# Kernel tuning notes

Hardware: AMD Instinct MI355X
Metric: run time of the kernel (lower is better)

Reference implementation:

```python
import math
import jax, jax.numpy as jnp
from jax import lax
import numpy as np

D_MODEL = 1024
BATCH = 8
SEQ = 4096
DEPTH = 2

PLE_DIM = 256
D_FF = 2816
RMS_EPS = 1e-6
N_NORMS = 8

A_GROUPS = 4
A_WIDTH = 256
A_GROUP_DIM = A_WIDTH // A_GROUPS
A_CHUNK = 128

B_GROUPS = 4
B_WIDTH = 256
B_GROUP_DIM = B_WIDTH // B_GROUPS
CONV_W = 4
LRU_C = 8.0

C_HEADS = 8
C_KV_GROUPS = 2
C_HPG = C_HEADS // C_KV_GROUPS
HEAD_DIM = 64
C_WIDTH = C_HEADS * HEAD_DIM
KV_W = C_KV_GROUPS * HEAD_DIM
CMP_LEN = 32
CMP_STRIDE = 16
CMP_HIDDEN = 128
SEL_LEN = 64
SEL_TOP = 16
WINDOW = 512
Q_BLOCK = 64
FORCE_SCORE = 1e4
NEG = -1e30

N_BUCKETS = 32
MAX_DISTANCE = 1024

D_MIX = A_WIDTH + B_WIDTH + C_WIDTH
IN_SPLITS = (A_WIDTH, A_WIDTH, B_WIDTH, B_WIDTH, C_WIDTH, KV_W, KV_W, KV_W, KV_W, KV_W, KV_W, C_HEADS, C_HEADS, C_HEADS)
N_IN = 2 * A_WIDTH + 2 * B_WIDTH + C_WIDTH + 6 * KV_W + 3 * C_HEADS


def rmsnorm(x, g):
    xf = x.astype(jnp.float32)
    y = xf * lax.rsqrt(jnp.mean(xf * xf, axis=-1, keepdims=True) + RMS_EPS)
    return (y * g.astype(jnp.float32)).astype(x.dtype)


def swiglu(x, wg, wu, wd):
    return (jax.nn.silu(x @ wg) * (x @ wu)) @ wd


def t5_bucket(dist):
    n = jnp.maximum(dist, 0)
    max_exact = N_BUCKETS // 2
    nf = jnp.maximum(n, max_exact).astype(jnp.float32)
    large = max_exact + (jnp.log(nf / max_exact) / math.log(MAX_DISTANCE / max_exact)
                         * (N_BUCKETS - max_exact)).astype(jnp.int32)
    large = jnp.minimum(large, N_BUCKETS - 1)
    return jnp.where(n < max_exact, n, large)


def spatial_gating(u, v, norm_g, w_s, b_s):
    bn, s, _ = u.shape
    nc = s // A_CHUNK
    v = rmsnorm(v, norm_g).reshape(bn, nc, A_CHUNK, A_GROUPS, A_GROUP_DIM)
    w = jnp.where(jnp.tril(jnp.ones((A_CHUNK, A_CHUNK), bool)), w_s, 0)
    mixed = jnp.einsum('gts,bcsgd->bctgd', w, v) + b_s.T[None, None, :, :, None]
    return u * mixed.reshape(bn, s, A_WIDTH)


def rg_lru_block(xb, gate, conv_w, conv_b, wa, ba, wx, bx, lam):
    bn, s, w = xb.shape
    xp = jnp.pad(xb, ((0, 0), (CONV_W - 1, 0), (0, 0)))
    xc = sum(xp[:, k:k + s] * conv_w[k] for k in range(CONV_W)) + conv_b
    xg = xc.reshape(bn, s, B_GROUPS, B_GROUP_DIM)
    r = jax.nn.sigmoid(jnp.einsum('bsgi,gij->bsgj', xg, wa).reshape(bn, s, w) + ba)
    i = jax.nn.sigmoid(jnp.einsum('bsgi,gij->bsgj', xg, wx).reshape(bn, s, w) + bx)
    log_a = -LRU_C * r.astype(jnp.float32) * jax.nn.softplus(-lam.astype(jnp.float32))
    a = jnp.exp(log_a)
    b_in = jnp.sqrt(-jnp.expm1(2.0 * log_a)) * (i * xc).astype(jnp.float32)

    def combine(left, right):
        a1, b1 = left
        a2, b2 = right
        return a1 * a2, a2 * b1 + b2

    _, hs = lax.associative_scan(combine, (a, b_in), axis=1)
    return hs.astype(xb.dtype) * jax.nn.gelu(gate)


def compress(k, pos, w1, b1, w2, b2):
    bn, s, g, d = k.shape
    n_cmp = (s - CMP_LEN) // CMP_STRIDE + 1
    idx = jnp.arange(n_cmp)[:, None] * CMP_STRIDE + jnp.arange(CMP_LEN)[None, :]
    blk = k[:, idx] + pos[None, None, :, None, :]
    blk = jnp.moveaxis(blk, 3, 2).reshape(bn, n_cmp, g, CMP_LEN * d)
    return jax.nn.gelu(blk @ w1 + b1) @ w2 + b2


def nsa(q, kc_raw, vc_raw, ks, vs, kw, vw, gc, gs, gw, rel_bias, cmp_pos, cmp_w1, cmp_b1, cmp_w2, cmp_b2):
    bn, s = q.shape[:2]
    G, R, D = C_KV_GROUPS, C_HPG, HEAD_DIM
    n_cmp = (s - CMP_LEN) // CMP_STRIDE + 1
    n_sel = s // SEL_LEN
    top = min(SEL_TOP, n_sel)
    nq = s // Q_BLOCK
    scale = HEAD_DIM ** -0.5

    kc = compress(kc_raw, cmp_pos[0], cmp_w1[0], cmp_b1[0], cmp_w2[0], cmp_b2[0])
    vc = compress(vc_raw, cmp_pos[1], cmp_w1[1], cmp_b1[1], cmp_w2[1], cmp_b2[1])
    cs = jnp.arange(n_cmp) * CMP_STRIDE
    cmp_end = cs + CMP_LEN - 1
    ss = jnp.arange(n_sel) * SEL_LEN
    overlap = jnp.clip(jnp.minimum(cs[:, None] + CMP_LEN, ss[None] + SEL_LEN)
                       - jnp.maximum(cs[:, None], ss[None]), 0, None).astype(jnp.float32) / CMP_LEN
    ks_blk = ks.reshape(bn, n_sel, SEL_LEN, G, D).transpose(0, 3, 1, 2, 4)
    vs_blk = vs.reshape(bn, n_sel, SEL_LEN, G, D).transpose(0, 3, 1, 2, 4)
    kw_pad = jnp.pad(kw, ((0, 0), (WINDOW, 0), (0, 0), (0, 0)))
    vw_pad = jnp.pad(vw, ((0, 0), (WINDOW, 0), (0, 0), (0, 0)))
    rb_heads = rel_bias.astype(jnp.float32).reshape(N_BUCKETS, G, R)
    rb_grp = rb_heads.transpose(1, 0, 2)
    bi = jnp.arange(bn)[:, None, None, None]
    gi = jnp.arange(G)[None, None, :, None]
    gi5 = jnp.arange(G)[None, None, :, None, None]
    j_sel = jnp.arange(n_sel)

    def block_fn(args):
        c, qc = args
        t = c * Q_BLOCK + jnp.arange(Q_BLOCK)
        d_c = t[:, None] - cmp_end[None]
        ok_c = d_c >= 0
        lg = (jnp.einsum('btgrd,bngd->bgrtn', qc, kc).astype(jnp.float32) * scale
              + rb_heads[t5_bucket(d_c)].transpose(2, 3, 0, 1))
        p_c = jax.nn.softmax(jnp.where(ok_c, lg, NEG), axis=-1) * ok_c
        o_c = jnp.einsum('bgrtn,bngd->btgrd', p_c.astype(vc.dtype), vc)
        imp = jnp.einsum('bgrtn,nj->btgj', p_c, overlap)
        blk_t = (t // SEL_LEN)[None, :, None, None]
        forced = (j_sel == 0) | (j_sel == blk_t) | (j_sel == blk_t - 1)
        score = jnp.where(j_sel <= blk_t, jnp.where(forced, FORCE_SCORE, imp), -1.0)
        top_v, top_i = lax.top_k(score, top)
        kg = ks_blk[bi, gi, top_i]
        vg = vs_blk[bi, gi, top_i]
        tok = top_i[..., None] * SEL_LEN + jnp.arange(SEL_LEN)
        d_s = t[None, :, None, None, None] - tok
        ok_s = (d_s >= 0) & (top_v >= 0.0)[..., None]
        bias_s = jnp.moveaxis(rb_grp[gi5, t5_bucket(d_s)], -1, 3)
        lg = jnp.einsum('btgrd,btgkld->btgrkl', qc, kg).astype(jnp.float32) * scale + bias_s
        lg = jnp.where(ok_s[:, :, :, None], lg, NEG)
        p_s = jax.nn.softmax(lg.reshape(bn, Q_BLOCK, G, R, top * SEL_LEN), axis=-1).reshape(lg.shape)
        o_s = jnp.einsum('btgrkl,btgkld->btgrd', p_s.astype(vg.dtype), vg)
        kwc = lax.dynamic_slice_in_dim(kw_pad, c * Q_BLOCK, Q_BLOCK + WINDOW, axis=1)
        vwc = lax.dynamic_slice_in_dim(vw_pad, c * Q_BLOCK, Q_BLOCK + WINDOW, axis=1)
        spos = c * Q_BLOCK - WINDOW + jnp.arange(Q_BLOCK + WINDOW)
        d_w = t[:, None] - spos[None]
        ok_w = (d_w >= 0) & (d_w < WINDOW) & (spos[None] >= 0)
        lg = (jnp.einsum('btgrd,bsgd->bgrts', qc, kwc).astype(jnp.float32) * scale
              + rb_heads[t5_bucket(d_w)].transpose(2, 3, 0, 1))
        p_w = jax.nn.softmax(jnp.where(ok_w, lg, NEG), axis=-1)
        o_w = jnp.einsum('bgrts,bsgd->btgrd', p_w.astype(vwc.dtype), vwc)
        return o_c, o_s, o_w

    q_blocks = jnp.moveaxis(q.reshape(bn, nq, Q_BLOCK, G, R, D), 1, 0)
    o_c, o_s, o_w = lax.map(block_fn, (jnp.arange(nq), q_blocks))

    def unblock(o):
        return jnp.moveaxis(o, 0, 1).reshape(bn, s, C_HEADS, D)

    out = (jax.nn.sigmoid(gc)[..., None] * unblock(o_c)
           + jax.nn.sigmoid(gs)[..., None] * unblock(o_s)
           + jax.nn.sigmoid(gw)[..., None] * unblock(o_w))
    return out.reshape(bn, s, C_WIDTH)


def setup_inputs(seed: int = 0) -> dict:
    key = jax.random.key(seed)
    ks = jax.random.split(key, 26)
    L = DEPTH

    def nrm(k, shape, scale):
        return jax.random.normal(k, shape, jnp.float32) * scale

    lam_u = jax.random.uniform(ks[17], (L, B_WIDTH), jnp.float32, 0.9, 0.999)
    lam_s = lam_u ** (1.0 / LRU_C)
    return {
        "x": nrm(ks[0], (BATCH, SEQ, D_MODEL), 1.0),
        "p": nrm(ks[1], (L, BATCH, SEQ, PLE_DIM), 1.0),
        "rel_bias": nrm(ks[2], (N_BUCKETS, C_HEADS), 0.2),
        "norm_g": 1.0 + nrm(ks[3], (L, N_NORMS, D_MODEL), 0.05),
        "ffn_w_gate": nrm(ks[4], (L, 2, D_MODEL, D_FF), D_MODEL ** -0.5),
        "ffn_w_up": nrm(ks[5], (L, 2, D_MODEL, D_FF), D_MODEL ** -0.5),
        "ffn_w_down": nrm(ks[6], (L, 2, D_FF, D_MODEL), D_FF ** -0.5),
        "w_in": nrm(ks[7], (L, D_MODEL, N_IN), D_MODEL ** -0.5),
        "w_out": nrm(ks[8], (L, D_MIX, D_MODEL), D_MIX ** -0.5),
        "sgu_norm_g": 1.0 + nrm(ks[9], (L, A_WIDTH), 0.05),
        "sgu_w": nrm(ks[10], (L, A_GROUPS, A_CHUNK, A_CHUNK), A_CHUNK ** -0.5),
        "sgu_b": 1.0 + nrm(ks[11], (L, A_GROUPS, A_CHUNK), 0.1),
        "conv_w": nrm(ks[12], (L, CONV_W, B_WIDTH), CONV_W ** -0.5),
        "conv_b": nrm(ks[13], (L, B_WIDTH), 0.01),
        "lru_wa": nrm(ks[14], (L, B_GROUPS, B_GROUP_DIM, B_GROUP_DIM), B_GROUP_DIM ** -0.5),
        "lru_ba": nrm(ks[15], (L, B_WIDTH), 0.01),
        "lru_wx": nrm(ks[16], (L, B_GROUPS, B_GROUP_DIM, B_GROUP_DIM), B_GROUP_DIM ** -0.5),
        "lru_bx": nrm(ks[18], (L, B_WIDTH), 0.01),
        "lru_lambda": jnp.log(lam_s) - jnp.log1p(-lam_s),
        "cmp_pos": nrm(ks[19], (L, 2, CMP_LEN, HEAD_DIM), 0.02),
        "cmp_w1": nrm(ks[20], (L, 2, CMP_LEN * HEAD_DIM, CMP_HIDDEN), (CMP_LEN * HEAD_DIM) ** -0.5),
        "cmp_b1": nrm(ks[21], (L, 2, CMP_HIDDEN), 0.01),
        "cmp_w2": nrm(ks[22], (L, 2, CMP_HIDDEN, HEAD_DIM), CMP_HIDDEN ** -0.5),
        "cmp_b2": nrm(ks[23], (L, 2, HEAD_DIM), 0.01),
        "ple_w_gate": nrm(ks[24], (L, D_MODEL, D_MODEL), D_MODEL ** -0.5),
        "ple_w_proj": nrm(ks[25], (L, PLE_DIM, D_MODEL), PLE_DIM ** -0.5),
    }


def reference(x, p, rel_bias, norm_g, ffn_w_gate, ffn_w_up, ffn_w_down, w_in, w_out,
              sgu_norm_g, sgu_w, sgu_b, conv_w, conv_b, lru_wa, lru_ba, lru_wx, lru_bx, lru_lambda,
              cmp_pos, cmp_w1, cmp_b1, cmp_w2, cmp_b2, ple_w_gate, ple_w_proj):
    bn, s, _ = x.shape
    split_points = np.cumsum(IN_SPLITS)[:-1].tolist()
    h = x
    for i in range(DEPTH):
        g = norm_g[i]
        f = swiglu(rmsnorm(h, g[0]), ffn_w_gate[i, 0], ffn_w_up[i, 0], ffn_w_down[i, 0])
        h = h + 0.5 * rmsnorm(f, g[1])
# ... rest of the reference not shown
```

## Files before the change

### kernel.hip

```cpp
#include <hip/hip_runtime.h>
#include <hip/hip_cooperative_groups.h>
#include <cstdint>
#include <cstdio>
namespace cg = cooperative_groups;

#ifndef MK_FUSED
#define MK_FUSED 1
#endif

typedef unsigned short bf16_t;
typedef short bf16x8 __attribute__((ext_vector_type(8)));
typedef short bf16x4 __attribute__((ext_vector_type(4)));
typedef float f32x4 __attribute__((ext_vector_type(4)));
typedef unsigned long long u64;
typedef unsigned u32x4 __attribute__((ext_vector_type(4)));
typedef unsigned u32x2 __attribute__((ext_vector_type(2)));

constexpr int M_TOK = 32768, DM = 1024, DFF = 2816, NGU = 5632, NIN = 2328, LDZ = 2560, SEQ = 4096;
constexpr int NPHASE = 27;
constexpr int ZC_AU = 0, ZC_AV = 256, ZC_BX = 512, ZC_BG = 768, ZC_Q = 1024, ZC_KC = 1536, ZC_VC = 1664, ZC_KS = 1792, ZC_VS = 1920,
              ZC_KW = 2048, ZC_VW = 2176, ZC_GC = 2304, ZC_GS = 2312, ZC_GW = 2320;

constexpr size_t SZ_WGU = (size_t)NGU * 1024 * 2, SZ_WD = (size_t)1024 * DFF * 2, SZ_WIN = (size_t)LDZ * 1024 * 2, SZ_SQ = (size_t)1024 * 1024 * 2,
                 SZ_WPP = (size_t)1024 * 256 * 2, SZ_CW1 = (size_t)128 * 2048 * 2;
constexpr size_t OFF_WGU = 0;
constexpr size_t OFF_WD = OFF_WGU + 4 * SZ_WGU;
constexpr size_t OFF_WIN = OFF_WD + 4 * SZ_WD;
constexpr size_t OFF_WOUT = OFF_WIN + 2 * SZ_WIN;
constexpr size_t OFF_WPG = OFF_WOUT + 2 * SZ_SQ;
constexpr size_t OFF_WPP = OFF_WPG + 2 * SZ_SQ;
constexpr size_t OFF_CW1 = OFF_WPP + 2 * SZ_WPP;
constexpr size_t OFF_CB1 = OFF_CW1 + 4 * SZ_CW1;
constexpr size_t OFF_SGUW = OFF_CB1 + 4096;
constexpr size_t OFF_WAT = OFF_SGUW + 2 * 4 * 128 * 128 * 2;
constexpr size_t OFF_WXT = OFF_WAT + 2 * 4 * 64 * 64 * 2;
constexpr size_t OFF_PBF = OFF_WXT + 2 * 4 * 64 * 64 * 2;
constexpr size_t OFF_A = OFF_PBF + (size_t)2 * M_TOK * 256 * 2;
constexpr size_t OFF_BIG = OFF_A + (size_t)M_TOK * 1024 * 2;
constexpr size_t OFF_F = OFF_BIG + (size_t)M_TOK * DFF * 2;
constexpr size_t OFF_KC = OFF_F + (size_t)M_TOK * 1024 * 4;
constexpr size_t OFF_CARRY = OFF_KC + (size_t)2 * 8 * 2 * 256 * 64 * 2;
constexpr size_t OFF_BAR = OFF_CARRY + (size_t)2 * 8 * 4 * 64 * 64 * 4;
constexpr size_t WS_NEED = OFF_BAR + 16384;

struct Params {
  const float *x, *p, *rel_bias, *norm_g, *ffn_wg, *ffn_wu, *ffn_wd, *w_in, *w_out, *sgu_ng, *sgu_w, *sgu_b, *conv_w, *conv_b,
      *lru_wa, *lru_ba, *lru_wx, *lru_bx, *lru_lam, *cmp_pos, *cmp_w1, *cmp_b1, *cmp_w2, *cmp_b2, *ple_wg, *ple_wp;
  float* out;
  char* ws;
};

__device__ __forceinline__ int opaque_tid() { int t; asm volatile("v_mov_b32 %0, %1" : "=v"(t) : "v"(threadIdx.x)); return t; }
#define TIDX opaque_tid()
#define HTID (opaque_tid() & 255)
#define HBLK (opaque_tid() >> 8)
__device__ __forceinline__ float bf2f(bf16_t v) { return __uint_as_float(((unsigned)v) << 16); }
__device__ __forceinline__ bf16_t f2bf(float f) { unsigned u = __float_as_uint(f); u += 0x7fffu + ((u >> 16) & 1u); return (bf16_t)(u >> 16); }
__device__ __forceinline__ unsigned pk2(float lo, float hi) { unsigned r; asm("v_cvt_pk_bf16_f32 %0, %1, %2" : "=v"(r) : "v"(lo), "v"(hi)); return r; }
__device__ __forceinline__ float sigm(float x) { return __builtin_amdgcn_rcpf(1.f + __expf(-x)); }
__device__ __forceinline__ float gelu_t(float x) { float u = 0.7978845608028654f * (x + 0.044715f * x * x * x); return x * __builtin_amdgcn_rcpf(1.f + __expf(-2.f * u)); }
__device__ __forceinline__ float silu_f(float x) { return x * __builtin_amdgcn_rcpf(1.f + __expf(-x)); }
__device__ __forceinline__ f32x4 mfma16(bf16x8 a, bf16x8 b, f32x4 c) { return __builtin_amdgcn_mfma_f32_16x16x32_bf16(a, b, c, 0, 0, 0); }
__device__ __forceinline__ void glds16(const void* g, void* l) {
  __builtin_amdgcn_global_load_lds((const __attribute__((address_space(1))) unsigned*)g, (__attribute__((address_space(3))) unsigned*)l, 16, 0, 0);
}
__device__ __forceinline__ f32x4 zero4() { f32x4 z; asm volatile("v_mov_b32 %0, 0\n\tv_mov_b32 %1, 0\n\tv_mov_b32 %2, 0\n\tv_mov_b32 %3, 0" : "=v"(z[0]), "=v"(z[1]), "=v"(z[2]), "=v"(z[3])); return z; }
__device__ __forceinline__ float wave_sum(float v) {
#pragma unroll
  for (int o = 32; o > 0; o >>= 1) v += __shfl_xor(v, o);
  return v;
}
__device__ __forceinline__ void unpack8(const u32x4 u, float* f) {
  f[0] = __uint_as_float(u.x << 16); f[1] = __uint_as_float(u.x & 0xffff0000u);
  f[2] = __uint_as_float(u.y << 16); f[3] = __uint_as_float(u.y & 0xffff0000u);
  f[4] = __uint_as_float(u.z << 16); f[5] = __uint_as_float(u.z & 0xffff0000u);
  f[6] = __uint_as_float(u.w << 16); f[7] = __uint_as_float(u.w & 0xffff0000u);
}

__device__ __forceinline__ void tr_cvt_tile(const float* __restrict__ src, int N, int K, bf16_t* __restrict__ dst, int ldd, int rs, int ro, int tile, bool active, float* lds) {
  const int ntn = (N + 63) >> 6, tk = tile / ntn, tn = tile - tk * ntn, k0 = tk * 64, n0 = tn * 64, tid = HTID;
#pragma unroll
  for (int ps = 0; ps < 4; ++ps) {
    const int i = ps * 16 + (tid >> 4), j = (tid & 15) * 4;
    float4 v = make_float4(0.f, 0.f, 0.f, 0.f);
    if (active && n0 + j < N) v = *(const float4*)(src + (size_t)(k0 + i) * N + n0 + j);
    float* d = lds + i * 65 + j; d[0] = v.x; d[1] = v.y; d[2] = v.z; d[3] = v.w;
  }
  __syncthreads();
  const int j = tid >> 2, kq = tid & 3, n = n0 + j;
  if (active && n < N) {
    unsigned w[8];
#pragma unroll
    for (int q = 0; q < 8; ++q) w[q] = pk2(lds[(kq * 16 + 2 * q) * 65 + j], lds[(kq * 16 + 2 * q + 1) * 65 + j]);
    bf16_t* o = dst + (size_t)((n >> 4) * rs + (n & 15) + ro) * ldd + k0 + kq * 16;
    *(uint4*)o = make_uint4(w[0], w[1], w[2], w[3]);
    *(uint4*)(o + 8) = make_uint4(w[4], w[5], w[6], w[7]);
  }
  __syncthreads();
}
__device__ __forceinline__ void tr_cvt(const float* src, int N, int K, bf16_t* dst, int ldd, int rs, int ro, char* ldsc) {
  const int nt = ((N + 63) >> 6) * (K >> 6), hb = HBLK;
  float* lds = (float*)(ldsc + hb * 65536);
  for (int t0 = blockIdx.x * 2; t0 < nt; t0 += gridDim.x * 2) tr_cvt_tile(src, N, K, dst, ldd, rs, ro, t0 + hb, t0 + hb < nt, lds);
}

struct RowRegs { float4 h[4]; u32x2 f[4]; };
__device__ __forceinline__ void rn_load(RowRegs& R, const float* hin, const bf16_t* f, int row, int lane) {
#pragma unroll
  for (int i = 0; i < 4; ++i) R.h[i] = *(const float4*)(hin + (size_t)row * 1024 + i * 256 + lane * 4);
  if (f) {
#pragma unroll
    for (int i = 0; i < 4; ++i) R.f[i] = *(const u32x2*)(f + (size_t)row * 1024 + i * 256 + lane * 4);
  }
}
__device__ __forceinline__ void rn_proc(RowRegs& R, float* hout, bool has_f, float scale, const float* gpost, const float* gpre, bf16_t* a, int row, int lane) {
  if (has_f) {
    float fv[4][4]; float ss = 0.f;
#pragma unroll
    for (int i = 0; i < 4; ++i) {
      fv[i][0] = __uint_as_float(R.f[i].x << 16); fv[i][1] = __uint_as_float(R.f[i].x & 0xffff0000u);
      fv[i][2] = __uint_as_float(R.f[i].y << 16); fv[i][3] = __uint_as_float(R.f[i].y & 0xffff0000u);
      ss += fv[i][0] * fv[i][0] + fv[i][1] * fv[i][1] + fv[i][2] * fv[i][2] + fv[i][3] * fv[i][3];
    }
    ss = wave_sum(ss);
    const float r = rsqrtf(ss * (1.f / 1024.f) + 1e-6f) * scale;
#pragma unroll
    for (int i = 0; i < 4; ++i) { const float4 g = *(const float4*)(gpost + i * 256 + lane * 4);
      R.h[i].x += fv[i][0] * r * g.x; R.h[i].y += fv[i][1] * r * g.y; R.h[i].z += fv[i][2] * r * g.z; R.h[i].w += fv[i][3] * r * g.w; }
  }
  if (hout) {
#pragma unroll
    for (int i = 0; i < 4; ++i) *(float4*)(hout + (size_t)row * 1024 + i * 256 + lane * 4) = R.h[i];
  }
  if (a) {
    float ss = 0.f;
#pragma unroll
    for (int i = 0; i < 4; ++i) ss += R.h[i].x * R.h[i].x + R.h[i].y * R.h[i].y + R.h[i].z * R.h[i].z + R.h[i].w * R.h[i].w;
    ss = wave_sum(ss);
    const float r = rsqrtf(ss * (1.f / 1024.f) + 1e-6f);
#pragma unroll
    for (int i = 0; i < 4; ++i) { const float4 g = *(const float4*)(gpre + i * 256 + lane * 4);
      u32x2 o; o.x = pk2(R.h[i].x * r * g.x, R.h[i].y * r * g.y); o.y = pk2(R.h[i].z * r * g.z, R.h[i].w * r * g.w);
      *(u32x2*)(a + (size_t)row * 1024 + i * 256 + lane * 4) = o; }
  }
}
__device__ __forceinline__ void resnorm_phase(const float* hin, float* hout, const bf16_t* f, float scale, const float* gpost, const float* gpre, bf16_t* a) {
  const int tid = TIDX, lane = tid & 63, stride = gridDim.x * 8;
  int r0 = blockIdx.x * 8 + (tid >> 6), r1 = r0 + stride;
  RowRegs A, B;
  if (r0 < M_TOK) rn_load(A, hin, f, r0, lane);
  for (;;) {
    if (r0 >= M_TOK) break;
    if (r1 < M_TOK) rn_load(B, hin, f, r1, lane);
    rn_proc(A, hout, f != nullptr, scale, gpost, gpre, a, r0, lane);
    r0 += 2 * stride;
    if (r1 >= M_TOK) break;
    if (r0 < M_TOK) rn_load(A, hin, f, r0, lane);
    rn_proc(B, hout, f != nullptr, scale, gpost, gpre, a, r1, lane);
    r1 += 2 * stride;
  }
}

__device__ __forceinline__ void prep_phase(const Params& P, char* ldsc) {
  char* ws = P.ws;
  for (int l = 0; l < 2; ++l) {
    for (int j = 0; j < 2; ++j) {
      const int lj = l * 2 + j;
      bf16_t* wgu = (bf16_t*)(ws + OFF_WGU + lj * SZ_WGU);
      tr_cvt(P.ffn_wg + (size_t)lj * 1024 * DFF, DFF, 1024, wgu, 1024, 32, 0, ldsc);
      tr_cvt(P.ffn_wu + (size_t)lj * 1024 * DFF, DFF, 1024, wgu, 1024, 32, 16, ldsc);
      tr_cvt(P.ffn_wd + (size_t)lj * DFF * 1024, 1024, DFF, (bf16_t*)(ws + OFF_WD + lj * SZ_WD), DFF, 16, 0, ldsc);
      tr_cvt(P.cmp_w1 + (size_t)lj * 2048 * 128, 128, 2048, (bf16_t*)(ws + OFF_CW1 + lj * SZ_CW1), 2048, 16, 0, ldsc);
    }
    tr_cvt(P.w_in + (size_t)l * 1024 * NIN, NIN, 1024, (bf16_t*)(ws + OFF_WIN + l * SZ_WIN), 1024, 16, 0, ldsc);
    tr_cvt(P.w_out + (size_t)l * 1024 * 1024, 1024, 1024, (bf16_t*)(ws + OFF_WOUT + l * SZ_SQ), 1024, 16, 0, ldsc);
    tr_cvt(P.ple_wg + (size_t)l * 1024 * 1024, 1024, 1024, (bf16_t*)(ws + OFF_WPG + l * SZ_SQ), 1024, 16, 0, ldsc);
    tr_cvt(P.ple_wp + (size_t)l * 256 * 1024, 1024, 256, (bf16_t*)(ws + OFF_WPP + l * SZ_WPP), 256, 16, 0, ldsc);
    for (int g = 0; g < 4; ++g) {
      tr_cvt(P.lru_wa + (size_t)(l * 4 + g) * 4096, 64, 64, (bf16_t*)(ws + OFF_WAT) + (l * 4 + g) * 4096, 64, 16, 0, ldsc);
      tr_cvt(P.lru_wx + (size_t)(l * 4 + g) * 4096, 64, 64, (bf16_t*)(ws + OFF_WXT) + (l * 4 + g) * 4096, 64, 16, 0, ldsc);
    }
  }
  const int tid = TIDX, gtid = blockIdx.x * 512 + tid, gn = gridDim.x * 512;
  for (int i = gtid; i < 2 * (LDZ - NIN) * 1024 / 8; i += gn) {
    const int l = i / ((LDZ - NIN) * 128), r = i - l * ((LDZ - NIN) * 128);
    *(f32x4*)((bf16_t*)(ws + OFF_WIN + l * SZ_WIN) + (size_t)NIN * 1024 + (size_t)r * 8) = zero4();
// ... 255 lines not shown
#pragma unroll
        for (int i = 0; i < 16; ++i) accv[i] += v[i] * cw[i];
      }
    }
#pragma unroll
    for (int i = 0; i < 16; ++i) { xcf[t * 64 + q * 16 + i] = accv[i]; xcb[t * 72 + q * 16 + i] = f2bf(accv[i]); }
  }
  __syncthreads();
  {
    const bf16_t* wa = (const bf16_t*)(P.ws + OFF_WAT) + (layer * 4 + g) * 4096;
    const bf16_t* wx = (const bf16_t*)(P.ws + OFF_WXT) + (layer * 4 + g) * 4096;
    f32x4 ar[4] = {}, ai[4] = {};
#pragma unroll
    for (int ks = 0; ks < 2; ++ks) {
      const bf16x8 xf = *(const bf16x8*)(xcb + (16 * w + fr) * 72 + ks * 32 + 8 * fq);
#pragma unroll
      for (int jn = 0; jn < 4; ++jn) {
        const bf16x8 fa = *(const bf16x8*)(wa + (jn * 16 + fr) * 64 + ks * 32 + 8 * fq);
        const bf16x8 fx = *(const bf16x8*)(wx + (jn * 16 + fr) * 64 + ks * 32 + 8 * fq);
        ar[jn] = mfma16(fa, xf, ar[jn]); ai[jn] = mfma16(fx, xf, ai[jn]);
      }
    }
    const int t = 16 * w + fr;
#pragma unroll
    for (int jn = 0; jn < 4; ++jn)
#pragma unroll
      for (int e = 0; e < 4; ++e) {
        const int j = jn * 16 + 4 * fq + e, ch = layer * 256 + g * 64 + j;
        const float r = sigm(ar[jn][e] + P.lru_ba[ch]), ig = sigm(ai[jn][e] + P.lru_bx[ch]);
        const float lam = P.lru_lam[ch];
        const float xe = __expf(-lam);
        float m8; asm volatile("v_mov_b32 %0, 0xc1000000" : "=v"(m8));
        const float la = m8 * r * (xe * (1.f - xe * (0.5f - xe * (1.f / 3.f))));
        const float av = __expf(la);
        const float y2 = 2.f * la;
        const float om = -y2 * (1.f + y2 * (0.5f + y2 * ((1.f / 6.f) + y2 * ((1.f / 24.f) + y2 * ((1.f / 120.f) + y2 * (1.f / 720.f))))));
        const float bv = sqrtf(om) * (ig * xcf[t * 64 + j]);
        aA[t * 64 + j] = av; bB[t * 64 + j] = bv;
      }
  }
  __syncthreads();
  {
    const int q = tid >> 6, j = tid & 63;
    float Pq = 1.f, hq = 0.f;
#pragma unroll
    for (int i = 0; i < 16; ++i) { const int t = q * 16 + i; const float av = aA[t * 64 + j], bv = bB[t * 64 + j]; hq = av * hq + bv; Pq *= av; aA[t * 64 + j] = Pq; bB[t * 64 + j] = hq; }
    sm[q * 64 + j] = Pq; sm[256 + q * 64 + j] = hq;
    __syncthreads();
    float Pin = 1.f, Hin = 0.f;
    for (int qq = 0; qq < q; ++qq) { const float pp = sm[qq * 64 + j], hh = sm[256 + qq * 64 + j]; Hin = pp * Hin + hh; Pin *= pp; }
    float hl = 0.f, pl = 1.f;
#pragma unroll
    for (int i = 0; i < 16; ++i) { const int t = q * 16 + i; hl = bB[t * 64 + j] + aA[t * 64 + j] * Hin; pl = aA[t * 64 + j] * Pin;
      const size_t o = (tokb + c * 64 + t) * 256 + g * 64 + j; hsl[o] = hl; Pc[o] = pl; }
    if (q == 3) { const int o = ((b * 4 + g) * 64 + c) * 64 + j; carryP[o] = pl; carryH[o] = hl; }
  }
  __syncthreads();
}

__device__ __forceinline__ void mixB2_item(int idx, const bf16_t* z, const float* hsl, const float* Pc, const float* carryP, const float* carryH, bf16_t* y) {
  const int c = idx & 63, g = (idx >> 6) & 3, b = idx >> 8;
  const int q = HTID >> 6, j = HTID & 63;
  const float* cp = carryP + (size_t)((b * 4 + g) * 64) * 64 + j;
  const float* chh = carryH + (size_t)((b * 4 + g) * 64) * 64 + j;
  float H = 0.f;
  for (int c0 = 0; c0 < c; c0 += 8) {
    float pv[8], hv[8];
#pragma unroll
    for (int i = 0; i < 8; ++i) { const bool ok = c0 + i < c; pv[i] = ok ? cp[(c0 + i) * 64] : 1.f; hv[i] = ok ? chh[(c0 + i) * 64] : 0.f; }
#pragma unroll
    for (int i = 0; i < 8; ++i) H = pv[i] * H + hv[i];
  }
  const size_t tokb = (size_t)b * SEQ + c * 64 + q * 16;
#pragma unroll 4
  for (int i = 0; i < 16; ++i) {
    const size_t o = (tokb + i) * 256 + g * 64 + j;
    const float h = hsl[o] + Pc[o] * H;
    const float gt = bf2f(z[(tokb + i) * LDZ + ZC_BG + g * 64 + j]);
    y[(tokb + i) * 1024 + 256 + g * 64 + j] = f2bf(h * gelu_t(gt));
  }
}

__device__ __forceinline__ void compress_item(const Params& P, int layer, int idx, const bf16_t* z, bf16_t* kcv, char* lds) {
  const int nb = idx & 7, g = (idx >> 3) & 1, b = (idx >> 4) & 7, kv = idx >> 7;
  const int tid = HTID, lane = tid & 63, w = tid >> 6, fr = lane & 15, fq = lane >> 4;
  const int n0 = nb * 32, col = (kv ? ZC_VC : ZC_KC) + g * 64;
  const bf16_t* w1t = (const bf16_t*)(P.ws + OFF_CW1 + (size_t)(layer * 2 + kv) * SZ_CW1);
  float* hid = (float*)lds;
  f32x4 acc[2][2] = {};
  const bf16_t* zb[2]; const bf16_t* wb[2];
#pragma unroll
  for (int nf = 0; nf < 2; ++nf) { int n = n0 + nf * 16 + fr; if (n > 254) n = 254; zb[nf] = z + ((size_t)b * SEQ + 16 * n) * LDZ + col + 8 * fq; }
#pragma unroll
  for (int jf = 0; jf < 2; ++jf) wb[jf] = w1t + (size_t)(32 * w + jf * 16 + fr) * 2048 + 8 * fq;
#pragma unroll 4
  for (int ks = 0; ks < 64; ++ks) {
    const int l = ks >> 1, d0 = (ks & 1) * 32;
    bf16x8 xf[2], wf[2];
#pragma unroll
    for (int nf = 0; nf < 2; ++nf) xf[nf] = *(const bf16x8*)(zb[nf] + (size_t)l * LDZ + d0);
#pragma unroll
    for (int jf = 0; jf < 2; ++jf) wf[jf] = *(const bf16x8*)(wb[jf] + ks * 32);
#pragma unroll
    for (int jf = 0; jf < 2; ++jf)
#pragma unroll
      for (int nf = 0; nf < 2; ++nf) acc[jf][nf] = mfma16(wf[jf], xf[nf], acc[jf][nf]);
  }
  const float* cb1 = (const float*)(P.ws + OFF_CB1) + (layer * 2 + kv) * 128;
#pragma unroll
  for (int jf = 0; jf < 2; ++jf)
#pragma unroll
    for (int nf = 0; nf < 2; ++nf)
#pragma unroll
      for (int e = 0; e < 4; ++e) { const int j = 32 * w + jf * 16 + 4 * fq + e; hid[(nf * 16 + fr) * 129 + j] = gelu_t(acc[jf][nf][e] + cb1[j]); }
  __syncthreads();
  {
    const int n = tid >> 3, d0 = (tid & 7) * 8;
    const float* w2 = P.cmp_w2 + (size_t)(layer * 2 + kv) * 128 * 64 + d0;
    const float* b2 = P.cmp_b2 + (layer * 2 + kv) * 64 + d0;
    float o[8];
#pragma unroll
    for (int e = 0; e < 8; ++e) o[e] = b2[e];
    for (int j = 0; j < 128; ++j) {
      const float hv = hid[n * 129 + j]; const float4 wa = *(const float4*)(w2 + j * 64), wb2 = *(const float4*)(w2 + j * 64 + 4);
      o[0] += hv * wa.x; o[1] += hv * wa.y; o[2] += hv * wa.z; o[3] += hv * wa.w; o[4] += hv * wb2.x; o[5] += hv * wb2.y; o[6] += hv * wb2.z; o[7] += hv * wb2.w;
    }
    const bool valid = (n0 + n) < 255;
    uint4 ov = make_uint4(pk2(o[0], o[1]), pk2(o[2], o[3]), pk2(o[4], o[5]), pk2(o[6], o[7]));
    if (!valid) { ov.x = 0u; ov.y = 0u; ov.z = 0u; ov.w = 0u; }
    *(uint4*)(kcv + ((size_t)((kv * 8 + b) * 2 + g) * 256 + n0 + n) * 64 + d0) = ov;
  }
  __syncthreads();
}

constexpr int NSA_KT = 0, NSA_VT = 16384, NSA_T = 33792, NSA_TW = NSA_T + 4 * 4160 * 4, NSA_IMP = NSA_TW + 4 * 640 * 4, NSA_WU = NSA_IMP + 2 * 16640;
constexpr int LDS_ST = 147456;
constexpr float LOG2E = 1.4426950408889634f;

__device__ __forceinline__ void nsa_tables(const Params& P, int g, char* lds) {
  float* T = (float*)(lds + NSA_T);
  float* TW = (float*)(lds + NSA_TW);
  const int tid = TIDX;
  for (int i = tid; i < 4160; i += 512) {
    const int n = i - 64;
    int bk = n;
    if (n >= 16) bk = 16 + (n >= 21) + (n >= 27) + (n >= 35) + (n >= 46) + (n >= 59) + (n >= 77) + (n >= 99) + (n >= 128) + (n >= 166) + (n >= 216) + (n >= 280) + (n >= 363) + (n >= 470) + (n >= 609) + (n >= 790);
#pragma unroll
    for (int r = 0; r < 4; ++r) {
      const float v = n >= 0 ? P.rel_bias[bk * 8 + g * 4 + r] * LOG2E : -__builtin_inff();
      T[r * 4160 + i] = v;
      if (i < 640) TW[r * 640 + i] = (n < 512) ? v : -__builtin_inff();
    }
  }
  __syncthreads();
}

struct KVRegs { u32x4 k0, v0; };
__device__ __forceinline__ void kv_gload(KVRegs& r, const bf16_t* kb, const bf16_t* vb, size_t stride) {
  const int tid = TIDX, row = tid >> 3, cq = tid & 7;
  r.k0 = *(const u32x4*)(kb + row * stride + cq * 8); r.v0 = *(const u32x4*)(vb + row * stride + cq * 8);
}
__device__ __forceinline__ void kv_lwrite(const KVRegs& r, char* lds, int buf) {
  const int tid = TIDX, row = tid >> 3, cq = tid & 7;
  char* kt = lds + NSA_KT + buf * 8192 + row * 128;
  *(u32x4*)(kt + ((cq ^ (row & 7)) << 4)) = r.k0;
  bf16_t* vt = (bf16_t*)(lds + NSA_VT + buf * 8704) + (cq * 8) * 68 + row;
#pragma unroll
  for (int i = 0; i < 4; ++i) { vt[(2 * i) * 68] = (bf16_t)(r.v0[i] & 0xffffu); vt[(2 * i + 1) * 68] = (bf16_t)(r.v0[i] >> 16); }
}

template <int MODE>
__device__ __forceinline__ void nsa_compute(int cur, int buf, int t, int hl, u64 mymask, const bf16x8 (&Qf)[2][2], f32x4 (&O)[4][2], float (&m)[2], float (&l)[2],
                                            const float (&inv)[2], float* impw, char* lds) {
  const int lane = TIDX & 63, fr = lane & 15, fq = lane >> 4;
  const char* kt = lds + NSA_KT + buf * 8192;
  const bf16_t* vt = (const bf16_t*)(lds + NSA_VT + buf * 8704);
  const bool selok = (MODE == 2) ? (((mymask >> cur) & 1ull) != 0ull) : true;
  const float* tb = (MODE == 3) ? (const float*)(lds + NSA_TW) + hl * 640 : (const float*)(lds + NSA_T) + hl * 4160;
  constexpr int TS = (MODE == 3) ? 640 : 4160;
  const int base = (MODE <= 1) ? (t - 31 - 16 * (cur * 64 + 4 * fq) + 64) : (t - cur * 64 - 4 * fq + 64);
#pragma unroll
  for (int s2 = 0; s2 < 2; ++s2) {
    f32x4 S[2][2];
    S[0][0] = zero4(); S[0][1] = zero4(); S[1][0] = zero4(); S[1][1] = zero4();
#pragma unroll
    for (int ks = 0; ks < 2; ++ks)
#pragma unroll
      for (int kk = 0; kk < 2; ++kk) {
        const bf16x8 kf = *(const bf16x8*)(kt + (32 * s2 + 16 * kk + fr) * 128 + (((ks * 4 + fq) ^ (fr & 7)) << 4));
#pragma unroll
        for (int r = 0; r < 2; ++r) S[kk][r] = mfma16(kf, Qf[r][ks], S[kk][r]);
      }
    bf16x8 Pf[2];
    float g1s[2] = {0.f, 0.f}, p3s[2] = {0.f, 0.f};
#pragma unroll
    for (int r = 0; r < 2; ++r) {
      float sv[2][4];
#pragma unroll
      for (int kk = 0; kk < 2; ++kk)
#pragma unroll
        for (int e = 0; e < 4; ++e) {
          const int off = 32 * s2 + 16 * kk + e;
          int idx;
          if (MODE <= 1) { idx = base - 16 * off; idx = idx > 0 ? idx : 0; } else idx = base - off;
          sv[kk][e] = S[kk][r][e] * (0.125f * LOG2E) + tb[r * TS + idx];
        }
      float pv[2][4];
      if (MODE == 1) {
#pragma unroll
        for (int kk = 0; kk < 2; ++kk)
#pragma unroll
          for (int e = 0; e < 4; ++e) pv[kk][e] = __builtin_amdgcn_exp2f(sv[kk][e] - m[r]) * inv[r];
#pragma unroll
// ... 125 lines not shown
    const float* imp1 = imp0 + 4 * (16 * 65);
    u64* MK = (u64*)(lds + NSA_WU) + 8;
    const u64 V = (c >= 63) ? ~0ull : ((1ull << (c + 1)) - 1ull);
    const bool forced = (lane == 0) | (lane == c) | (lane == c - 1);
    for (int q8 = 0; q8 < 8; ++q8) {
      const int qq = hp * 8 + q8;
      const float sv = imp0[qq * 65 + lane] + imp1[qq * 65 + lane];
      const unsigned u = __float_as_uint(forced ? 1e4f : sv);
      u64 mk = V;
      if (c + 1 > 16) {
        unsigned thr = 0u;
        for (int bb = 30; bb >= 0; --bb) { const unsigned cand = thr | (1u << bb); const u64 ge = __ballot(u >= cand) & V; if (__popcll(ge) >= 16) thr = cand; }
        const u64 G = __ballot(u > thr) & V, E = __ballot(u == thr) & V;
        const int need = 16 - (int)__popcll(G);
        const int below = (int)__popcll(E & ((1ull << lane) - 1ull));
        const bool se = (((E >> lane) & 1ull) != 0ull) && (below < need);
        mk = G | __ballot(se);
      }
      if (lane == 0) MK[qg * 16 + qq] = mk;
      wU |= mk;
    }
  }
  u64* WU = (u64*)(lds + NSA_WU);
  if (lane == 0) WU[w8] = wU;
  __syncthreads();
  const u64 U = WU[0] | WU[1] | WU[2] | WU[3] | WU[4] | WU[5] | WU[6] | WU[7];
  const u64 mymask = ((const u64*)(lds + NSA_WU) + 8)[qg * 16 + fr];
  for (int br = 0; br < 2; ++br) {
    NSA_RESET();
    int zg;
    if (br == 0) {
      nsa_branch<2>(0, 0, U, z + tokb * LDZ + ZC_KS + g * 64, z + tokb * LDZ + ZC_VS + g * 64, LDZ, t, hp * 2, mymask, Qf, O, m, l, inv, impw, lds);
      zg = ZC_GS;
    } else {
      const int kt0 = c > 8 ? c - 8 : 0;
      nsa_branch<3>(kt0, c - kt0 + 1, 0ull, z + tokb * LDZ + ZC_KW + g * 64, z + tokb * LDZ + ZC_VW + g * 64, LDZ, t, hp * 2, 0ull, Qf, O, m, l, inv, impw, lds);
      zg = ZC_GW;
    }
#pragma unroll
    for (int r = 0; r < 2; ++r) {
      float lt = l[r]; lt += __shfl_xor(lt, 16); lt += __shfl_xor(lt, 32);
      const float gt = sigm(bf2f(zq[zg + hb + r])) * (lt > 0.f ? 1.f / lt : 0.f);
#pragma unroll
      for (int df = 0; df < 4; ++df) {
        bf16_t* yp = yo + r * 64 + df * 16;
        const u32x2 pr = *(const u32x2*)yp;
        u32x2 o; o.x = pk2(__uint_as_float(pr.x << 16) + O[df][r][0] * gt, __uint_as_float(pr.x & 0xffff0000u) + O[df][r][1] * gt);
        o.y = pk2(__uint_as_float(pr.y << 16) + O[df][r][2] * gt, __uint_as_float(pr.y & 0xffff0000u) + O[df][r][3] * gt);
        *(u32x2*)yp = o;
      }
    }
  }
  __syncthreads();
}

__device__ __forceinline__ void run_phase(const Params& P, int ph, char* lds) {
  char* ws = P.ws;
  asm volatile("" : "+s"(ws));
  bf16_t* abuf = (bf16_t*)(ws + OFF_A);
  bf16_t* big = (bf16_t*)(ws + OFF_BIG);
  bf16_t* fbuf = (bf16_t*)(ws + OFF_F);
  float* hsl = (float*)(ws + OFF_F); float* Pc = hsl + (size_t)M_TOK * 256;
  bf16_t* kcv = (bf16_t*)(ws + OFF_KC);
  float* carryP = (float*)(ws + OFF_CARRY); float* carryH = carryP + 8 * 4 * 64 * 64;
  if (ph == 0) { prep_phase(P, lds); return; }
  const int layer = (ph - 1) / 13, sp = (ph - 1) % 13;
  const float* ng = P.norm_g + (size_t)layer * 8 * 1024;
#ifdef ONLY_SP
  if (sp != ONLY_SP) return;
#endif
  switch (sp) {
    case 0: case 8: {
      const int lj = layer * 2 + (sp == 8);
      gemm_up_phase(abuf, (const bf16_t*)(ws + OFF_WGU + lj * SZ_WGU), big, lds);
    } break;
    case 1: case 9: {
      const int lj = layer * 2 + (sp == 9);
      gemm_bf16_phase(big, DFF, (const bf16_t*)(ws + OFF_WD + lj * SZ_WD), DFF, 4, fbuf, 1024, lds);
    } break;
    case 2: resnorm_phase(layer == 0 ? P.x : P.out, P.out, fbuf, 0.5f, ng + 1 * 1024, ng + 2 * 1024, abuf); break;
    case 3: gemm_bf16_phase(abuf, 1024, (const bf16_t*)(ws + OFF_WIN + layer * SZ_WIN), 1024, LDZ / 256, big, LDZ, lds); break;
    case 4: {
      const int hb = HBLK; char* hl = lds + hb * 65536;
      for (int it = blockIdx.x * 2 + hb; it < 256; it += gridDim.x * 2) compress_item(P, layer, it, big, kcv, hl);
      for (int it = blockIdx.x * 2 + hb; it < 1024; it += gridDim.x * 2) mixA_item(P, layer, it, big, abuf, hl);
      for (int it = blockIdx.x * 2 + hb; it < 2048; it += gridDim.x * 2) mixB1_item(P, layer, it, big, hsl, Pc, carryP, carryH, hl);
    } break;
    case 5: {
      nsa_tables(P, blockIdx.x & 1, lds);
      for (int it = blockIdx.x; it < 1024; it += gridDim.x) {
        const int rnd = it / 256, pos = it % 256;
        const int c = (rnd & 1) ? (rnd >> 1) * 16 + (pos >> 4) : 63 - (rnd >> 1) * 16 - (pos >> 4);
        const int bg = pos & 15;
        nsa_item(P, bg >> 1, bg & 1, c, big, kcv, abuf, lds);
      }
      const int hb = HBLK;
      for (int it = blockIdx.x * 2 + hb; it < 2048; it += gridDim.x * 2) mixB2_item(it, big, hsl, Pc, carryP, carryH, abuf);
    } break;
    case 6: gemm_bf16_phase(abuf, 1024, (const bf16_t*)(ws + OFF_WOUT + layer * SZ_SQ), 1024, 4, fbuf, 1024, lds); break;
    case 7: resnorm_phase(P.out, P.out, fbuf, 1.0f, ng + 3 * 1024, ng + 4 * 1024, abuf); break;
    case 10:
      gemm_bf16_phase((const bf16_t*)(ws + OFF_PBF) + (size_t)layer * M_TOK * 256, 256, (const bf16_t*)(ws + OFF_WPP + layer * SZ_WPP), 256, 4, big, 1024, lds);
      resnorm_phase(P.out, P.out, fbuf, 0.5f, ng + 5 * 1024, ng + 6 * 1024, abuf);
      break;
    case 11: gemm_ple_phase(abuf, (const bf16_t*)(ws + OFF_WPG + layer * SZ_SQ), big, fbuf, lds); break;
    case 12: resnorm_phase(P.out, P.out, fbuf, 1.0f, ng + 7 * 1024, layer == 0 ? P.norm_g + 8 * 1024 : nullptr, layer == 0 ? abuf : nullptr); break;
  }
}

#define XB_TMO      128
#define XB_XCNT(j)  (256  + 64 * (j))
#define XB_XSUB(j)  (1280 + 64 * (j))
#define XB_XGEN(j)  (2304 + 64 * (j))
#define XB_TOP      3328
#define XB_TOPGEN   3392
#define XCD_BAR_WORDS 3456
#define XB_SPIN_CAP (1u << 20)
#define LAS __attribute__((address_space(3)))
__device__ __forceinline__ unsigned xb_ld(unsigned* p)              { return __hip_atomic_load(p, __ATOMIC_RELAXED, __HIP_MEMORY_SCOPE_AGENT); }
__device__ __forceinline__ unsigned xb_add(unsigned* p, unsigned v) { return __hip_atomic_fetch_add(p, v, __ATOMIC_RELAXED, __HIP_MEMORY_SCOPE_AGENT); }
__device__ __forceinline__ unsigned xb_xcc_id() { return (unsigned)__builtin_amdgcn_s_getreg((3 << 11) | 20) & 0xFu; }
#define XB_SPIN(cond, bar) do { unsigned _sp = 0; while (cond) { __builtin_amdgcn_s_sleep(1); \
    if ((++_sp & 255u) == 0u) { if (xb_ld(&(bar)[XB_TMO])) break; if (_sp > XB_SPIN_CAP) { atomicAdd(&(bar)[XB_TMO], 1u); break; } } } } while (0)
struct XcdBarrier { unsigned* bar; unsigned x; volatile LAS unsigned* st; };
__device__ __forceinline__ XcdBarrier xcd_barrier_post(unsigned* bar, volatile LAS unsigned* st) {
    XcdBarrier b; b.bar = bar; b.x = xb_xcc_id(); b.st = st;
    if (threadIdx.x == 0) (void)xb_add(&bar[XB_XCNT(b.x)], 1u);
    return b;
}
__device__ __forceinline__ void xcd_barrier_complete(unsigned* bar, unsigned x, unsigned& nloc, unsigned& nx) {
    const unsigned G = gridDim.x * gridDim.y * gridDim.z;
    unsigned sum, cnt, mine, sp = 0u;
    for (;;) {
        sum = 0u; cnt = 0u; mine = 0u;
#pragma unroll
        for (unsigned j = 0; j < 16; ++j) { const unsigned c = xb_ld(&bar[XB_XCNT(j)]); sum += c; cnt += (c > 0u) ? 1u : 0u; mine = (j == x) ? c : mine; }
        if (sum == G) break;
        __builtin_amdgcn_s_sleep(1);
        if ((++sp & 255u) == 0u) { if (xb_ld(&bar[XB_TMO])) break; if (sp > XB_SPIN_CAP) { atomicAdd(&bar[XB_TMO], 1u); break; } }
    }
    nloc = mine > 0u ? mine : 1u; nx = cnt > 0u ? cnt : 1u;
}
__device__ __forceinline__ void xcd_barrier(const XcdBarrier& b) {
    asm volatile("s_waitcnt vmcnt(0)" ::: "memory");
    __syncthreads();
    if (threadIdx.x == 0) {
        unsigned* bar = b.bar;
        __builtin_amdgcn_s_waitcnt(0);
        unsigned nloc = b.st[0], nx = b.st[1];
        if (nloc == 0u) { xcd_barrier_complete(bar, b.x, nloc, nx); b.st[0] = nloc; b.st[1] = nx; }
        const unsigned old = xb_add(&bar[XB_XSUB(b.x)], 1u);
        const unsigned gen = old / nloc;
        if (old + 1u == (gen + 1u) * nloc) {
            __builtin_amdgcn_fence(__ATOMIC_RELEASE, "agent");
            asm volatile("s_waitcnt vmcnt(0)" ::: "memory");
            const unsigned og = xb_add(&bar[XB_TOP], 1u);
            const unsigned tg = og / nx;
            if (og + 1u == (tg + 1u) * nx) xb_add(&bar[XB_TOPGEN], 1u);
            else XB_SPIN(xb_ld(&bar[XB_TOPGEN]) == tg, bar);
            __builtin_amdgcn_fence(__ATOMIC_ACQUIRE, "agent");
            xb_add(&bar[XB_XGEN(b.x)], 1u);
            asm volatile("s_waitcnt vmcnt(0)" ::: "memory");
        } else {
            XB_SPIN(xb_ld(&bar[XB_XGEN(b.x)]) == gen, bar);
            __builtin_amdgcn_fence(__ATOMIC_ACQUIRE, "agent");
            asm volatile("s_waitcnt vmcnt(0)" ::: "memory");
        }
// ... 51 lines not shown
```

Before: 5.543 ms.

## Split compress MLP over K across waves and batch weight-transpose tiles

The compression MLP work item now covers 16 compressed blocks instead of 32, doubling the item count. Its first GEMM is split along K across the four waves, with partial sums reduced through LDS before GELU. The second matmul gives each thread 4 outputs instead of 8, for more parallelism within the small compress phase. Separately, the weight transpose/convert routine handles three tiles per half-block per iteration, issuing all global loads before the LDS writes to raise memory-level parallelism and cut barriers. The cost is extra LDS traffic, an added sync in compress, and more registers in the transpose.

```diff
diff --git a/kernel.hip b/kernel.hip
--- a/kernel.hip
+++ b/kernel.hip
@@ -77,31 +77,46 @@
   f[6] = __uint_as_float(u.w << 16); f[7] = __uint_as_float(u.w & 0xffff0000u);
 }
 
-__device__ __forceinline__ void tr_cvt_tile(const float* __restrict__ src, int N, int K, bf16_t* __restrict__ dst, int ldd, int rs, int ro, int tile, bool active, float* lds) {
-  const int ntn = (N + 63) >> 6, tk = tile / ntn, tn = tile - tk * ntn, k0 = tk * 64, n0 = tn * 64, tid = HTID;
-#pragma unroll
-  for (int ps = 0; ps < 4; ++ps) {
-    const int i = ps * 16 + (tid >> 4), j = (tid & 15) * 4;
-    float4 v = make_float4(0.f, 0.f, 0.f, 0.f);
-    if (active && n0 + j < N) v = *(const float4*)(src + (size_t)(k0 + i) * N + n0 + j);
-    float* d = lds + i * 65 + j; d[0] = v.x; d[1] = v.y; d[2] = v.z; d[3] = v.w;
-  }
-  __syncthreads();
-  const int j = tid >> 2, kq = tid & 3, n = n0 + j;
-  if (active && n < N) {
-    unsigned w[8];
-#pragma unroll
-    for (int q = 0; q < 8; ++q) w[q] = pk2(lds[(kq * 16 + 2 * q) * 65 + j], lds[(kq * 16 + 2 * q + 1) * 65 + j]);
-    bf16_t* o = dst + (size_t)((n >> 4) * rs + (n & 15) + ro) * ldd + k0 + kq * 16;
-    *(uint4*)o = make_uint4(w[0], w[1], w[2], w[3]);
-    *(uint4*)(o + 8) = make_uint4(w[4], w[5], w[6], w[7]);
-  }
-  __syncthreads();
-}
-__device__ __forceinline__ void tr_cvt(const float* src, int N, int K, bf16_t* dst, int ldd, int rs, int ro, char* ldsc) {
-  const int nt = ((N + 63) >> 6) * (K >> 6), hb = HBLK;
+__device__ __forceinline__ void tr_cvt(const float* __restrict__ src, int N, int K, bf16_t* __restrict__ dst, int ldd, int rs, int ro, char* ldsc) {
+  const int ntn = (N + 63) >> 6, nt = ntn * (K >> 6), hb = HBLK, tid = HTID;
   float* lds = (float*)(ldsc + hb * 65536);
-  for (int t0 = blockIdx.x * 2; t0 < nt; t0 += gridDim.x * 2) tr_cvt_tile(src, N, K, dst, ldd, rs, ro, t0 + hb, t0 + hb < nt, lds);
+  for (int t0 = blockIdx.x * 6; t0 < nt; t0 += gridDim.x * 6) {
+    float4 v[3][4];
+#pragma unroll
+    for (int u = 0; u < 3; ++u) {
+      const int tile = t0 + hb * 3 + u, tk = tile / ntn, tn = tile - tk * ntn, k0 = tk * 64, n0 = tn * 64;
+      const bool active = tile < nt;
+#pragma unroll
+      for (int ps = 0; ps < 4; ++ps) {
+        const int i = ps * 16 + (tid >> 4), j = (tid & 15) * 4;
+        v[u][ps] = make_float4(0.f, 0.f, 0.f, 0.f);
+        if (active && n0 + j < N) v[u][ps] = *(const float4*)(src + (size_t)(k0 + i) * N + n0 + j);
+      }
+    }
+#pragma unroll
+    for (int u = 0; u < 3; ++u)
+#pragma unroll
+      for (int ps = 0; ps < 4; ++ps) {
+        const int i = ps * 16 + (tid >> 4), j = (tid & 15) * 4;
+        float* d = lds + u * 4160 + i * 65 + j; d[0] = v[u][ps].x; d[1] = v[u][ps].y; d[2] = v[u][ps].z; d[3] = v[u][ps].w;
+      }
+    __syncthreads();
+#pragma unroll
+    for (int u = 0; u < 3; ++u) {
+      const int tile = t0 + hb * 3 + u, tk = tile / ntn, tn = tile - tk * ntn, k0 = tk * 64, n0 = tn * 64;
+      const int j = tid >> 2, kq = tid & 3, n = n0 + j;
+      if (tile < nt && n < N) {
+        const float* l = lds + u * 4160;
+        unsigned w[8];
+#pragma unroll
+        for (int q = 0; q < 8; ++q) w[q] = pk2(l[(kq * 16 + 2 * q) * 65 + j], l[(kq * 16 + 2 * q + 1) * 65 + j]);
+        bf16_t* o = dst + (size_t)((n >> 4) * rs + (n & 15) + ro) * ldd + k0 + kq * 16;
+        u32x4 w0, w1; w0.x = w[0]; w0.y = w[1]; w0.z = w[2]; w0.w = w[3]; w1.x = w[4]; w1.y = w[5]; w1.z = w[6]; w1.w = w[7];
+        *(u32x4*)o = w0; *(u32x4*)(o + 8) = w1;
+      }
+    }
+    __syncthreads();
+  }
 }
 
 struct RowRegs { float4 h[4]; u32x2 f[4]; };
@@ -523,53 +538,48 @@
 }
 
 __device__ __forceinline__ void compress_item(const Params& P, int layer, int idx, const bf16_t* z, bf16_t* kcv, char* lds) {
-  const int nb = idx & 7, g = (idx >> 3) & 1, b = (idx >> 4) & 7, kv = idx >> 7;
+  const int nb = idx & 15, g = (idx >> 4) & 1, b = (idx >> 5) & 7, kv = idx >> 8;
   const int tid = HTID, lane = tid & 63, w = tid >> 6, fr = lane & 15, fq = lane >> 4;
-  const int n0 = nb * 32, col = (kv ? ZC_VC : ZC_KC) + g * 64;
+  const int n0 = nb * 16, col = (kv ? ZC_VC : ZC_KC) + g * 64;
   const bf16_t* w1t = (const bf16_t*)(P.ws + OFF_CW1 + (size_t)(layer * 2 + kv) * SZ_CW1);
-  float* hid = (float*)lds;
-  f32x4 acc[2][2] = {};
-  const bf16_t* zb[2]; const bf16_t* wb[2];
-#pragma unroll
-  for (int nf = 0; nf < 2; ++nf) { int n = n0 + nf * 16 + fr; if (n > 254) n = 254; zb[nf] = z + ((size_t)b * SEQ + 16 * n) * LDZ + col + 8 * fq; }
-#pragma unroll
-  for (int jf = 0; jf < 2; ++jf) wb[jf] = w1t + (size_t)(32 * w + jf * 16 + fr) * 2048 + 8 * fq;
+  float* part = (float*)lds;
+  float* hid = (float*)(lds + 34816);
+  f32x4 acc[8];
+#pragma unroll
+  for (int jf = 0; jf < 8; ++jf) acc[jf] = zero4();
+  int nn = n0 + fr; if (nn > 254) nn = 254;
+  const bf16_t* zb = z + ((size_t)b * SEQ + 16 * nn) * LDZ + col + 8 * fq;
+  const bf16_t* wb = w1t + (size_t)fr * 2048 + 8 * fq;
 #pragma unroll 4
-  for (int ks = 0; ks < 64; ++ks) {
-    const int l = ks >> 1, d0 = (ks & 1) * 32;
-    bf16x8 xf[2], wf[2];
-#pragma unroll
-    for (int nf = 0; nf < 2; ++nf) xf[nf] = *(const bf16x8*)(zb[nf] + (size_t)l * LDZ + d0);
-#pragma unroll
-    for (int jf = 0; jf < 2; ++jf) wf[jf] = *(const bf16x8*)(wb[jf] + ks * 32);
-#pragma unroll
-    for (int jf = 0; jf < 2; ++jf)
-#pragma unroll
-      for (int nf = 0; nf < 2; ++nf) acc[jf][nf] = mfma16(wf[jf], xf[nf], acc[jf][nf]);
-  }
+  for (int kk = 0; kk < 16; ++kk) {
+    const int ks = 16 * w + kk, l = ks >> 1, d0 = (ks & 1) * 32;
+    const bf16x8 xf = *(const bf16x8*)(zb + (size_t)l * LDZ + d0);
+#pragma unroll
+    for (int jf = 0; jf < 8; ++jf) { const bf16x8 wf = *(const bf16x8*)(wb + (size_t)jf * 16 * 2048 + ks * 32); acc[jf] = mfma16(wf, xf, acc[jf]); }
+  }
+#pragma unroll
+  for (int jf = 0; jf < 8; ++jf)
+#pragma unroll
+    for (int e = 0; e < 4; ++e) part[(w * 16 + fr) * 132 + jf * 16 + 4 * fq + e] = acc[jf][e];
+  __syncthreads();
   const float* cb1 = (const float*)(P.ws + OFF_CB1) + (layer * 2 + kv) * 128;
-#pragma unroll
-  for (int jf = 0; jf < 2; ++jf)
-#pragma unroll
-    for (int nf = 0; nf < 2; ++nf)
-#pragma unroll
-      for (int e = 0; e < 4; ++e) { const int j = 32 * w + jf * 16 + 4 * fq + e; hid[(nf * 16 + fr) * 129 + j] = gelu_t(acc[jf][nf][e] + cb1[j]); }
-  __syncthreads();
   {
-    const int n = tid >> 3, d0 = (tid & 7) * 8;
+    const int n = tid >> 4, j0 = (tid & 15) * 8;
+#pragma unroll
+    for (int e = 0; e < 8; ++e) { const int j = j0 + e; const float v = ((part[(0 * 16 + n) * 132 + j] + part[(1 * 16 + n) * 132 + j]) + part[(2 * 16 + n) * 132 + j]) + part[(3 * 16 + n) * 132 + j];
+      hid[n * 129 + j] = gelu_t(v + cb1[j]); }
+  }
+  __syncthreads();
+  {
+    const int n = tid >> 4, d0 = (tid & 15) * 4;
     const float* w2 = P.cmp_w2 + (size_t)(layer * 2 + kv) * 128 * 64 + d0;
-    const float* b2 = P.cmp_b2 + (layer * 2 + kv) * 64 + d0;
-    float o[8];
-#pragma unroll
-    for (int e = 0; e < 8; ++e) o[e] = b2[e];
-    for (int j = 0; j < 128; ++j) {
-      const float hv = hid[n * 129 + j]; const float4 wa = *(const float4*)(w2 + j * 64), wb2 = *(const float4*)(w2 + j * 64 + 4);
-      o[0] += hv * wa.x; o[1] += hv * wa.y; o[2] += hv * wa.z; o[3] += hv * wa.w; o[4] += hv * wb2.x; o[5] += hv * wb2.y; o[6] += hv * wb2.z; o[7] += hv * wb2.w;
-    }
-    const bool valid = (n0 + n) < 255;
-    uint4 ov = make_uint4(pk2(o[0], o[1]), pk2(o[2], o[3]), pk2(o[4], o[5]), pk2(o[6], o[7]));
-    if (!valid) { ov.x = 0u; ov.y = 0u; ov.z = 0u; ov.w = 0u; }
-    *(uint4*)(kcv + ((size_t)((kv * 8 + b) * 2 + g) * 256 + n0 + n) * 64 + d0) = ov;
+    const float4 bb = *(const float4*)(P.cmp_b2 + (layer * 2 + kv) * 64 + d0);
+    float o0 = bb.x, o1 = bb.y, o2 = bb.z, o3 = bb.w;
+#pragma unroll 8
+    for (int j = 0; j < 128; ++j) { const float hv = hid[n * 129 + j]; const float4 wa = *(const float4*)(w2 + j * 64); o0 += hv * wa.x; o1 += hv * wa.y; o2 += hv * wa.z; o3 += hv * wa.w; }
+    u32x2 ov; ov.x = pk2(o0, o1); ov.y = pk2(o2, o3);
+    if ((n0 + n) >= 255) { ov.x = 0u; ov.y = 0u; }
+    *(u32x2*)(kcv + ((size_t)((kv * 8 + b) * 2 + g) * 256 + n0 + n) * 64 + d0) = ov;
   }
   __syncthreads();
 }
@@ -861,7 +871,7 @@
     case 3: gemm_bf16_phase(abuf, 1024, (const bf16_t*)(ws + OFF_WIN + layer * SZ_WIN), 1024, LDZ / 256, big, LDZ, lds); break;
     case 4: {
       const int hb = HBLK; char* hl = lds + hb * 65536;
-      for (int it = blockIdx.x * 2 + hb; it < 256; it += gridDim.x * 2) compress_item(P, layer, it, big, kcv, hl);
+      for (int it = blockIdx.x * 2 + hb; it < 512; it += gridDim.x * 2) compress_item(P, layer, it, big, kcv, hl);
       for (int it = blockIdx.x * 2 + hb; it < 1024; it += gridDim.x * 2) mixA_item(P, layer, it, big, abuf, hl);
       for (int it = blockIdx.x * 2 + hb; it < 2048; it += gridDim.x * 2) mixB1_item(P, layer, it, big, hsl, Pc, carryP, carryH, hl);
     } break;
```

Result: no change. 5.503 ms (-0.7%).
